# Performance work log

Measured on AMD Instinct MI355X. Metric: run time of the kernel, lower is better.

The kernel has to match this reference:

```python
"""Hybrid bidirectional encoder trunk (2 layers) with parallel head groups.

Each layer: RMSNorm -> one combined input projection whose columns are split
between a multi-scale centred pooling mixer (4 channel groups, windows 2/4/8/16)
and a bidirectional order-2 Hyena long-convolution mixer -> concatenated
group outputs -> one output projection -> residual; then RMSNorm -> SwiGLU
FFN -> residual. 16 learned meta tokens are prepended before layer 1 and
dropped after the final RMSNorm.

Inputs:  x_prompt (BATCH, SEQ, D_MODEL), x_sample (DEC_BATCH, DEC_SEQ, D_MODEL),
         weights (leading DEPTH axis for per-layer arrays).
Outputs: (y_prompt (BATCH, SEQ, D_MODEL), y_sample (DEC_BATCH, DEC_SEQ, D_MODEL)).
"""
import math
import jax, jax.numpy as jnp
from jax import lax

D_MODEL = 2048
BATCH = 4
SEQ = 4096
DEPTH = 2
DEC_BATCH = 2
DEC_SEQ = 8192

N_META = 16
POOL_WIDTH = D_MODEL // 2
POOL_WINDOWS = (2, 4, 8, 16)
N_POOL_GROUPS = len(POOL_WINDOWS)
POOL_GROUP = POOL_WIDTH // N_POOL_GROUPS
HYENA_WIDTH = D_MODEL - POOL_WIDTH
HYENA_ORDER = 2
N_HYENA_PROJ = HYENA_ORDER + 1
SHORT_CONV = 3
FILTER_EMB = 33
FILTER_BANDS = (FILTER_EMB - 1) // 2
FILTER_WIDTH = 64
N_DIRS = 2
DECAY_TARGET = 1e-2
FAST_DECAY_PCT = 0.3
SLOW_DECAY_PCT = 1.5
IN_WIDTH = POOL_WIDTH + N_HYENA_PROJ * HYENA_WIDTH
FILTER_OUT = HYENA_ORDER * N_DIRS * HYENA_WIDTH
D_FF = -(-8 * D_MODEL // (3 * 256)) * 256
EPS = 1e-6


def rmsnorm(x, g):
    x32 = x.astype(jnp.float32)
    y = x32 * lax.rsqrt(jnp.mean(x32 * x32, axis=-1, keepdims=True) + EPS)
    return (y * g.astype(jnp.float32)).astype(x.dtype)


def pool_mixer(u, pool_w, pool_scale):
    B, L, C = u.shape
    u32 = u.astype(jnp.float32)
    cs = jnp.concatenate([jnp.zeros((B, 1, C), jnp.float32), jnp.cumsum(u32, axis=1)], axis=1)
    pos = jnp.arange(L)
    outs = []
    for g, w in enumerate(POOL_WINDOWS):
        lo = jnp.clip(pos - w // 2, 0, L)
        hi = jnp.clip(pos + w // 2, 0, L)
        csg = cs[..., g * POOL_GROUP:(g + 1) * POOL_GROUP]
        cnt = (hi - lo).astype(jnp.float32)[None, :, None]
        mean = (jnp.take(csg, hi, axis=1) - jnp.take(csg, lo, axis=1)) / cnt
        outs.append(mean - u32[..., g * POOL_GROUP:(g + 1) * POOL_GROUP])
    d = jnp.stack(outs, axis=2)
    y = jnp.einsum('blgc,gcd->blgd', d, pool_w.astype(jnp.float32)).reshape(B, L, C)
    return (y * pool_scale.astype(jnp.float32)).astype(u.dtype)


def short_conv(u, w, b):
    up = jnp.pad(u, ((0, 0), (1, 1), (0, 0)))
    return up[:, :-2] * w[0] + up[:, 1:-1] * w[1] + up[:, 2:] * w[2] + b


def hyena_filters(L, w1, b1, w2, b2, w3, b3, freq, w4):
    f32 = jnp.float32
    n = jnp.arange(L, dtype=f32)
    t = n / (L - 1)
    ang = (2.0 * math.pi / L) * n[:, None] * jnp.linspace(1e-4, FILTER_BANDS - 1, FILTER_BANDS, dtype=f32)[None, :]
    z = jnp.concatenate([t[:, None], jnp.cos(ang), -jnp.sin(ang)], axis=-1)
    fr = freq.astype(f32)
    h = jnp.sin(fr * (z @ w1.astype(f32) + b1.astype(f32)))
    h = jnp.sin(fr * (h @ w2.astype(f32) + b2.astype(f32)))
    h = jnp.sin(fr * (h @ w3.astype(f32) + b3.astype(f32)))
    k = (h @ w4.astype(f32)).reshape(L, HYENA_ORDER, N_DIRS, HYENA_WIDTH)
    deltas = jnp.linspace(math.log(DECAY_TARGET) / SLOW_DECAY_PCT,
                          math.log(DECAY_TARGET) / FAST_DECAY_PCT, HYENA_WIDTH, dtype=f32)
    decay = jnp.exp(-t[:, None] * jnp.abs(deltas)[None, :])
    return k * decay[:, None, None, :]


def long_conv(u, kf, kb, skip):
    B, L, C = u.shape
    u32 = u.astype(jnp.float32)
    kfull = jnp.concatenate([kf, jnp.zeros((1, C), jnp.float32), kb[:0:-1]], axis=0)
    U = jnp.fft.rfft(u32, n=2 * L, axis=1)
    K = jnp.fft.rfft(kfull, n=2 * L, axis=0)
    y = jnp.fft.irfft(U * K[None], n=2 * L, axis=1)[:, :L]
    return (y + u32 * skip.astype(jnp.float32)).astype(u.dtype)


def hyena_mixer(u, conv_w, conv_b, w1, b1, w2, b2, w3, b3, freq, w4, skip):
    L = u.shape[1]
    uc = short_conv(u, conv_w, conv_b)
    v, x1, x2 = jnp.split(uc, N_HYENA_PROJ, axis=-1)
    k = hyena_filters(L, w1, b1, w2, b2, w3, b3, freq, w4)
    z = x1 * long_conv(v, k[:, 0, 0], k[:, 0, 1], skip[0])
    return x2 * long_conv(z, k[:, 1, 0], k[:, 1, 1], skip[1])


def trunk(x, meta_tokens, norm1_g, in_proj, pool_w, pool_scale, hy_conv_w, hy_conv_b,
          flt_w1, flt_b1, flt_w2, flt_b2, flt_w3, flt_b3, flt_freq, flt_w4, hy_skip,
          out_proj, norm2_g, w_gate, w_up, w_down, final_g):
    B = x.shape[0]
    meta = jnp.broadcast_to(meta_tokens[None].astype(x.dtype), (B, N_META, D_MODEL))
    h = jnp.concatenate([meta, x], axis=1)
    for l in range(DEPTH):
        hn = rmsnorm(h, norm1_g[l])
        proj = hn @ in_proj[l]
        a = pool_mixer(proj[..., :POOL_WIDTH], pool_w[l], pool_scale[l])
        b = hyena_mixer(proj[..., POOL_WIDTH:], hy_conv_w[l], hy_conv_b[l],
                        flt_w1[l], flt_b1[l], flt_w2[l], flt_b2[l], flt_w3[l], flt_b3[l],
                        flt_freq[l], flt_w4[l], hy_skip[l])
        h = h + jnp.concatenate([a, b], axis=-1) @ out_proj[l]
        hn = rmsnorm(h, norm2_g[l])
        h = h + (jax.nn.silu(hn @ w_gate[l]) * (hn @ w_up[l])) @ w_down[l]
    return rmsnorm(h, final_g)[:, N_META:]


def setup_inputs(seed: int = 0) -> dict:
    key = jax.random.key(seed)
    ks = jax.random.split(key, 32)
    f32 = jnp.float32
    nrm = lambda k, shape, s: jax.random.normal(k, shape, f32) * s
    return {
        'x_prompt': nrm(ks[0], (BATCH, SEQ, D_MODEL), 1.0),
        'x_sample': nrm(ks[1], (DEC_BATCH, DEC_SEQ, D_MODEL), 1.0),
        'meta_tokens': nrm(ks[2], (N_META, D_MODEL), 1.0),
        'norm1_g': 1.0 + nrm(ks[3], (DEPTH, D_MODEL), 0.02),
        'in_proj': nrm(ks[4], (DEPTH, D_MODEL, IN_WIDTH), D_MODEL ** -0.5),
        'pool_w': nrm(ks[5], (DEPTH, N_POOL_GROUPS, POOL_GROUP, POOL_GROUP), POOL_GROUP ** -0.5),
        'pool_scale': 1.0 + nrm(ks[6], (DEPTH, POOL_WIDTH), 0.02),
        'hy_conv_w': nrm(ks[7], (DEPTH, SHORT_CONV, N_HYENA_PROJ * HYENA_WIDTH), SHORT_CONV ** -0.5),
        'hy_conv_b': nrm(ks[8], (DEPTH, N_HYENA_PROJ * HYENA_WIDTH), 0.02),
        'flt_w1': nrm(ks[9], (DEPTH, FILTER_EMB, FILTER_WIDTH), FILTER_EMB ** -0.5),
        'flt_b1': nrm(ks[10], (DEPTH, FILTER_WIDTH), 0.02),
        'flt_w2': nrm(ks[11], (DEPTH, FILTER_WIDTH, FILTER_WIDTH), FILTER_WIDTH ** -0.5),
        'flt_b2': nrm(ks[12], (DEPTH, FILTER_WIDTH), 0.02),
        'flt_w3': nrm(ks[13], (DEPTH, FILTER_WIDTH, FILTER_WIDTH), FILTER_WIDTH ** -0.5),
        'flt_b3': nrm(ks[14], (DEPTH, FILTER_WIDTH), 0.02),
        'flt_freq': 1.0 + nrm(ks[15], (DEPTH, FILTER_WIDTH), 0.02),
        'flt_w4': nrm(ks[16], (DEPTH, FILTER_WIDTH, FILTER_OUT), 0.05 * FILTER_WIDTH ** -0.5),
        'hy_skip': nrm(ks[17], (DEPTH, HYENA_ORDER, HYENA_WIDTH), 0.1),
        'out_proj': nrm(ks[18], (DEPTH, D_MODEL, D_MODEL), D_MODEL ** -0.5),
        'norm2_g': 1.0 + nrm(ks[19], (DEPTH, D_MODEL), 0.02),
        'w_gate': nrm(ks[20], (DEPTH, D_MODEL, D_FF), D_MODEL ** -0.5),
        'w_up': nrm(ks[21], (DEPTH, D_MODEL, D_FF), D_MODEL ** -0.5),
        'w_down': nrm(ks[22], (DEPTH, D_FF, D_MODEL), D_FF ** -0.5),
        'final_g': 1.0 + nrm(ks[23], (D_MODEL,), 0.02),
    }


def reference(x_prompt, x_sample, meta_tokens, norm1_g, in_proj, pool_w, pool_scale,
              hy_conv_w, hy_conv_b, flt_w1, flt_b1, flt_w2, flt_b2, flt_w3, flt_b3,
              flt_freq, flt_w4, hy_skip, out_proj, norm2_g, w_gate, w_up, w_down, final_g):
    y_prompt = trunk(x_prompt, meta_tokens, norm1_g, in_proj, pool_w, pool_scale, hy_conv_w, hy_conv_b,
                     flt_w1, flt_b1, flt_w2, flt_b2, flt_w3, flt_b3, flt_freq, flt_w4, hy_skip,
                     out_proj, norm2_g, w_gate, w_up, w_down, final_g)
    y_sample = trunk(x_sample, meta_tokens, norm1_g, in_proj, pool_w, pool_scale, hy_conv_w, hy_conv_b,
                     flt_w1, flt_b1, flt_w2, flt_b2, flt_w3, flt_b3, flt_freq, flt_w4, hy_skip,
                     out_proj, norm2_g, w_gate, w_up, w_down, final_g)
    return (y_prompt, y_sample)
```

## Files before the change

kernel.hip:

```cpp
#include <hip/hip_runtime.h>
#include <hip/hip_cooperative_groups.h>
#include <cstdio>
namespace cg = cooperative_groups;

#ifndef PHMASK
#define PHMASK 511
#endif
#ifndef SUB
#define SUB 7
#endif
#ifndef REPMASK
#define REPMASK 0
#endif
#ifndef HYREP
#define HYREP 1
#endif
#ifndef MEGA
#define MEGA 1
#endif

#define LAS __attribute__((address_space(3)))
typedef unsigned short bf16_t;
typedef short bf16x8 __attribute__((ext_vector_type(8)));
typedef float f32x4 __attribute__((ext_vector_type(4)));
// ... 233 lines not shown
                    for (int n = 0; n < 2; ++n) acc[a][b][m][n] = (f32x4){0.f, 0.f, 0.f, 0.f};
        cur = nxt; cA = nA; cB = nB; ++ui;
    }
    PG8_WAIT_V(0);
    if (wr == 0) PG8_BAR;
    PG8_BAR;
#undef PG8_SA
#undef PG8_SB
#undef PG8_STAGE
#undef PG8_LDA
#undef PG8_LDB
#undef PG8_MMA
#undef PG8_WAIT_V
#undef PG8_WAIT_L
#undef PG8_BAR
#undef PG8_SCHED
}
}

__device__ __forceinline__ void norm_rows(const DP& p, int mode, const float* gain) {
    const int lane = p.tid & 63, gw = p.bid * 8 + (p.tid >> 6), nw = p.nb * 8;
    float* tail = (float*)(p.ws_() + WS_TAIL); bf16_t* hn = (bf16_t*)(p.ws_() + WS_XA);
    const int nrows = (mode == 2) ? TREAL : TP;
    f32x4 g[8];
#pragma unroll
    for (int j = 0; j < 8; ++j) g[j] = *(const f32x4*)(gain + 4 * (lane + 64 * j));
    for (int r = gw; r < nrows; r += nw) {
        if (r >= TTOK) {
#pragma unroll
            for (int j = 0; j < 8; ++j) { *(u32x2*)(hn + (size_t)r * DM + 4 * (lane + 64 * j)) = (u32x2){0u, 0u};
                if (mode == 0) *(f32x4*)(tail + (size_t)(r - TREAL) * DM + 4 * (lane + 64 * j)) = (f32x4){0.f, 0.f, 0.f, 0.f}; }
            continue;
        }
        float* hrow = (r < TREAL) ? p.out_() + (size_t)r * DM : tail + (size_t)(r - TREAL) * DM;
        const float* src = hrow;
        if (mode == 0) src = (r < 16384) ? p.in_(0) + (size_t)r * DM : (r < TREAL) ? p.in_(1) + (size_t)(r - 16384) * DM : p.in_(2) + (size_t)((r - TREAL) & 15) * DM;
        f32x4 v[8]; float ss = 0.f;
#pragma unroll
        for (int j = 0; j < 8; ++j) { v[j] = *(const f32x4*)(src + 4 * (lane + 64 * j)); ss += v[j][0] * v[j][0] + v[j][1] * v[j][1] + v[j][2] * v[j][2] + v[j][3] * v[j][3]; }
        ss = wave_sum(ss);
        const float rstd = 1.0f / sqrtf(ss * (1.0f / DM) + EPSN);
#pragma unroll
        for (int j = 0; j < 8; ++j) {
            const f32x4 o = v[j] * rstd * g[j];
            if (mode == 0) *(f32x4*)(hrow + 4 * (lane + 64 * j)) = v[j];
            if (mode == 2) *(f32x4*)(hrow + 4 * (lane + 64 * j)) = o;
            else { u32x2 w; w.x = cvt_pk_bf16(o[0], o[1]); w.y = cvt_pk_bf16(o[2], o[3]); *(u32x2*)(hn + (size_t)r * DM + 4 * (lane + 64 * j)) = w; }
        }
    }
}

__device__ __forceinline__ void transpose_cvt(const DP& p, LAS unsigned char* lds, const float* src, int K, int N, bf16_t* dst, int ldd, int koff, int mode) {
    LAS float* tile = (LAS float*)lds;
    const int tid = p.tid, nkt = K / 64, nnt = N / 64;
    for (int t = p.bid; t < nkt * nnt; t += p.nb) {
        const int k0 = (t / nnt) * 64, n0 = (t % nnt) * 64;
#pragma unroll
        for (int it = 0; it < 2; ++it) { const int e = tid + it * 512, kk = e >> 4, n4 = e & 15;
            const f32x4 v = *(const f32x4*)(src + (size_t)(k0 + kk) * N + n0 + 4 * n4);
            tile[kk * 65 + 4 * n4 + 0] = v[0]; tile[kk * 65 + 4 * n4 + 1] = v[1]; tile[kk * 65 + 4 * n4 + 2] = v[2]; tile[kk * 65 + 4 * n4 + 3] = v[3]; }
        __syncthreads();
        { const int nn = tid >> 3, k8 = tid & 7; float f[8];
#pragma unroll
          for (int j = 0; j < 8; ++j) f[j] = tile[(8 * k8 + j) * 65 + nn];
          const int n = n0 + nn; const int drow = (mode == 0) ? n : ((n >> 7) * 256 + (n & 127) + (mode == 2 ? 128 : 0));
          u32x4 w; w.x = cvt_pk_bf16(f[0], f[1]); w.y = cvt_pk_bf16(f[2], f[3]); w.z = cvt_pk_bf16(f[4], f[5]); w.w = cvt_pk_bf16(f[6], f[7]);
          *(u32x4*)(dst + (size_t)drow * ldd + koff + k0 + 8 * k8) = w; }
        __syncthreads();
    }
}
__device__ __forceinline__ void fold_pool(const DP& p, const float* pw, const float* sc, const float* wo, bf16_t* dst) {
    const int tid = p.tid;
    for (int it = p.bid; it < 512; it += p.nb) {
        const int g = it >> 7, c8 = (it >> 2) & 31, n = (it & 3) * 512 + tid;
        float acc[8];
#pragma unroll
        for (int e = 0; e < 8; ++e) acc[e] = 0.f;
        const float* pwr = pw + (size_t)(g * 256 + c8 * 8) * 256;
        for (int d = 0; d < 256; ++d) {
            const float wv = wo[(size_t)(g * 256 + d) * DM + n] * sc[g * 256 + d];
#pragma unroll
            for (int e = 0; e < 8; ++e) acc[e] += pwr[e * 256 + d] * wv;
        }
        u32x4 w; w.x = cvt_pk_bf16(acc[0], acc[1]); w.y = cvt_pk_bf16(acc[2], acc[3]); w.z = cvt_pk_bf16(acc[4], acc[5]); w.w = cvt_pk_bf16(acc[6], acc[7]);
        *(u32x4*)(dst + (size_t)n * DM + g * 256 + c8 * 8) = w;
    }
}
__device__ __forceinline__ void prep_weights(const DP& p, LAS unsigned char* lds, int l) {
    transpose_cvt(p, lds, p.in_(4) + (size_t)l * DM * 4096, DM, 4096, (bf16_t*)(p.ws_() + WS_WIN), DM, 0, 0);
    transpose_cvt(p, lds, p.in_(18) + (size_t)l * DM * DM + (size_t)1024 * DM, 1024, DM, (bf16_t*)(p.ws_() + WS_WOUT), DM, 1024, 0);
    transpose_cvt(p, lds, p.in_(20) + (size_t)l * DM * DFF, DM, DFF, (bf16_t*)(p.ws_() + WS_WGU), DM, 0, 1);
    transpose_cvt(p, lds, p.in_(21) + (size_t)l * DM * DFF, DM, DFF, (bf16_t*)(p.ws_() + WS_WGU), DM, 0, 2);
    transpose_cvt(p, lds, p.in_(22) + (size_t)l * DFF * DM, DFF, DM, (bf16_t*)(p.ws_() + WS_WDN), DFF, 0, 0);
    fold_pool(p, p.in_(5) + (size_t)l * 4 * 256 * 256, p.in_(6) + (size_t)l * 1024, p.in_(18) + (size_t)l * DM * DM, (bf16_t*)(p.ws_() + WS_WOUT));
    { const float* w4 = p.in_(16) + (size_t)l * 64 * 4096; float* w4t = (float*)(p.ws_() + WS_W4T);
      for (int i = p.bid * NTHREADS + p.tid; i < 4096 * 64; i += p.nb * NTHREADS) w4t[i] = w4[(size_t)(i & 63) * 4096 + (i >> 6)]; }
}

__device__ __forceinline__ void mlp_layer(LAS float* hl, int lane, int nin, const float* w, const float* b, const float* fr) {
    float acc[64];
#pragma unroll
    for (int j = 0; j < 64; ++j) acc[j] = b[j];
#pragma unroll 1
    for (int i = 0; i < nin; ++i) {
        const float hv = hl[i * 64 + lane];
#pragma unroll
        for (int j = 0; j < 64; ++j) acc[j] += hv * w[i * 64 + j];
    }
#pragma unroll
    for (int j = 0; j < 64; ++j) hl[j * 64 + lane] = __sinf(fr[j] * acc[j]);
}
__device__ __forceinline__ void filter_h3(const DP& p, LAS unsigned char* lds, int l) {
    const int lane = p.tid & 63, wv = __builtin_amdgcn_readfirstlane(p.tid >> 6), gw = __builtin_amdgcn_readfirstlane(p.bid * 8 + (p.tid >> 6)), nw = p.nb * 8;
    const float* w1 = p.in_(9) + (size_t)l * 33 * 64; const float* b1 = p.in_(10) + l * 64;
    const float* w2 = p.in_(11) + (size_t)l * 64 * 64; const float* b2 = p.in_(12) + l * 64;
    const float* w3 = p.in_(13) + (size_t)l * 64 * 64; const float* b3 = p.in_(14) + l * 64;
    const float* fr = p.in_(15) + l * 64;
    float* h3 = (float*)(p.ws_() + WS_H3);
    LAS float* hl = (LAS float*)lds + wv * 4096;
    for (int item = gw; item < 129 + 65; item += nw) {
        const int tr = item < 129 ? 1 : 0, tile = tr ? item : item - 129, L = tr ? 8208 : 4112;
        const int n = tile * 64 + lane; const bool valid = n < L;
        const float nf = (float)n, t = nf / (float)(L - 1);
        hl[lane] = t;
#pragma unroll
        for (int b = 0; b < 16; ++b) { const float band = 1e-4f + (float)b * ((15.0f - 1e-4f) / 15.0f);
            const float ang = (6.283185307179586f / (float)L) * nf * band; hl[(1 + b) * 64 + lane] = __cosf(ang); hl[(17 + b) * 64 + lane] = -__sinf(ang); }
        mlp_layer(hl, lane, 33, w1, b1, fr);
        mlp_layer(hl, lane, 64, w2, b2, fr);
        mlp_layer(hl, lane, 64, w3, b3, fr);
        if (valid) { float* o = h3 + (size_t)((tr ? 0 : 8208) + n) * 64;
#pragma unroll
            for (int j = 0; j < 16; ++j) *(f32x4*)(o + 4 * j) = (f32x4){hl[(4 * j) * 64 + lane], hl[(4 * j + 1) * 64 + lane], hl[(4 * j + 2) * 64 + lane], hl[(4 * j + 3) * 64 + lane]}; }
    }
}
__device__ __forceinline__ bf16x8 cvt8(const f32x4 a, const f32x4 b) { u32x4 o; o.x = cvt_pk_bf16(a[0], a[1]); o.y = cvt_pk_bf16(a[2], a[3]); o.z = cvt_pk_bf16(b[0], b[1]); o.w = cvt_pk_bf16(b[2], b[3]); return __builtin_bit_cast(bf16x8, o); }
__device__ __forceinline__ void filter_gen(const DP& p, LAS unsigned char* lds, int l) {
    const int lane = p.tid & 63, wv = __builtin_amdgcn_readfirstlane(p.tid >> 6), gw = __builtin_amdgcn_readfirstlane(p.bid * 8 + (p.tid >> 6)), nw = p.nb * 8;
    const float* w4t = (const float*)(p.ws_() + WS_W4T); const float* h3 = (const float*)(p.ws_() + WS_H3);
    const float* skip = p.in_(17) + (size_t)l * 2 * 1024;
    LAS bf16_t* S = (LAS bf16_t*)(lds + wv * 8448);
    const int col = lane & 31, hh = lane >> 5;
    constexpr int NS = 2 * 65 * 8, NPI = 2 * 33 * 8;
    for (int item = gw; item < NS + NPI; item += nw) {
        const int tr = item < NS ? 1 : 0, it2 = tr ? item : item - NS;
        const int L = tr ? 8208 : 4112, GL = 2 * L;
        const int part = it2 & 7, bd = it2 >> 3, dir = bd & 1, b = bd >> 1, o = part >> 2, ct0 = (part & 3) * 8;
        const int nbase = 128 * b + dir;
        const float invL1 = 1.0f / (float)(L - 1);
        bf16x8 A[4][4];
#pragma unroll
        for (int r = 0; r < 4; ++r) {
            int n = nbase + 32 * r + col; n = n < L ? n : L - 1;
            const float* hr = h3 + (size_t)((tr ? 0 : 8208) + n) * 64 + 8 * hh;
#pragma unroll
            for (int s4 = 0; s4 < 4; ++s4) A[r][s4] = cvt8(*(const f32x4*)(hr + 16 * s4), *(const f32x4*)(hr + 16 * s4 + 4));
        }
        bf16_t* gbase = (bf16_t*)(p.ws_() + (tr ? WS_GFS : WS_GFP)) + (size_t)o * 1024 * GL;
        const int ebase = dir ? L + 128 * b : L - 128 * b - 128;
#pragma unroll 1
        for (int ct = 0; ct < 8; ++ct) {
            const int c = (ct0 + ct) * 32 + col;
            const float* wr = w4t + (size_t)(o * 2048 + dir * 1024 + c) * 64 + 8 * hh;
            bf16x8 Bf[4];
#pragma unroll
            for (int s4 = 0; s4 < 4; ++s4) Bf[s4] = cvt8(*(const f32x4*)(wr + 16 * s4), *(const f32x4*)(wr + 16 * s4 + 4));
            const float d0 = -3.0701134573253946f, d1 = -15.350567286626973f;
            const float kc = -fabsf(d0 + (float)c * ((d1 - d0) / 1023.0f)) * 1.4426950408889634f;
            const float sk = skip[o * 1024 + c];
#pragma unroll
            for (int r = 0; r < 4; ++r) {
                f32x16 acc;
#pragma unroll
                for (int i = 0; i < 16; ++i) acc[i] = 0.f;
#pragma unroll
                for (int s4 = 0; s4 < 4; ++s4) acc = __builtin_amdgcn_mfma_f32_32x32x16_bf16(A[r][s4], Bf[s4], acc, 0, 0, 0);
#pragma unroll
                for (int q = 0; q < 4; ++q) {
                    const int nl0 = 32 * r + 8 * q + 4 * hh;
                    float v[4];
#pragma unroll
                    for (int e = 0; e < 4; ++e) { const int n = nbase + nl0 + e; const float t = (float)n * invL1;
                        v[e] = acc[4 * q + e] * __builtin_amdgcn_exp2f(t * kc); }
                    if (r == 0 && q == 0) v[0] += (nbase + nl0 == 0 && dir == 0) ? sk : 0.f;
                    u32x2 w;
                    if (dir) { w.x = cvt_pk_bf16(v[0], v[1]); w.y = cvt_pk_bf16(v[2], v[3]); *(LAS u32x2*)(S + col * 132 + nl0) = w; }
                    else     { w.x = cvt_pk_bf16(v[3], v[2]); w.y = cvt_pk_bf16(v[1], v[0]); *(LAS u32x2*)(S + col * 132 + 124 - nl0) = w; }
                }
            }
#pragma unroll
            for (int u = 0; u < 8; ++u) {
// ... 30 lines not shown
            const float inv = 1.0f / (float)(hi - lo);
            const int row = seq_row(sq, pp);
            const u32x4 v = *(const u32x4*)(Pc + (size_t)row * 1024);
            u32x4 w;
            w.x = cvt_pk_bf16(s[0] * inv - bflo(v.x), s[1] * inv - bfhi(v.x)); w.y = cvt_pk_bf16(s[2] * inv - bflo(v.y), s[3] * inv - bfhi(v.y));
            w.z = cvt_pk_bf16(s[4] * inv - bflo(v.z), s[5] * inv - bfhi(v.z)); w.w = cvt_pk_bf16(s[6] * inv - bflo(v.w), s[7] * inv - bfhi(v.w));
            *(u32x4*)(mix + (size_t)row * DM + 8 * c8) = w;
            if (pp + hw < L) pool_acc(s, *(const u32x4*)(Pc + (size_t)seq_row(sq, pp + hw) * 1024), 1.0f);
            if (pp - hw >= 0) pool_acc(s, *(const u32x4*)(Pc + (size_t)seq_row(sq, pp - hw) * 1024), -1.0f);
        }
    }
}

constexpr int HYH_U = 0, HYH_FB = 35840, HYH_ZB = HYH_FB + 33280, HYH_RED = HYH_ZB + 512, HYH_SIZE = HYH_RED + 1024;
static_assert(2 * HYH_SIZE <= LDS_BYTES, "hyena LDS");
constexpr int FPAD = 176;
template <int TR> struct HG;
template <> struct HG<1> { static constexpr int L = 8208, B = 2, NSB = 16, BSE = 8720, NIN = 513, SQ0 = 4; };
template <> struct HG<0> { static constexpr int L = 4112, B = 4, NSB = 8,  BSE = 4416, NIN = 257, SQ0 = 0; };
__device__ __forceinline__ int uphys(int q) { return q + 8 * (q >> 7); }

struct ARaw { u32x2 w01, w23, w45; };
__device__ __forceinline__ ARaw hy_raw_a(const LAS unsigned char* p8) { ARaw r; r.w01 = *(const LAS u32x2*)p8; r.w23 = *(const LAS u32x2*)(p8 + 8); r.w45 = *(const LAS u32x2*)(p8 + 16); return r; }
__device__ __forceinline__ bf16x8 hy_fin_a(const ARaw& r, bool dsel, unsigned bsh) {
    const unsigned s0 = dsel ? r.w01.y : r.w01.x, s1 = dsel ? r.w23.x : r.w01.y, s2 = dsel ? r.w23.y : r.w23.x, s3 = dsel ? r.w45.x : r.w23.y, s4 = dsel ? r.w45.y : r.w45.x;
    u32x4 o; o.x = __builtin_amdgcn_alignbit(s1, s0, bsh); o.y = __builtin_amdgcn_alignbit(s2, s1, bsh); o.z = __builtin_amdgcn_alignbit(s3, s2, bsh); o.w = __builtin_amdgcn_alignbit(s4, s3, bsh);
    return __builtin_bit_cast(bf16x8, o);
}
template <int TR>
__device__ __forceinline__ void hy_conv(LAS unsigned char* hl, int wq, int lane, f32x16 (&acc)[4]) {
    typedef HG<TR> G;
    const LAS unsigned char* Ub = hl + HYH_U; const LAS unsigned char* FBb = hl + HYH_FB;
    asm volatile("" : "+v"(lane));
    const int n = lane & 31, h = lane >> 5;
    const int sbi = n % G::NSB, beta = n / G::NSB, sb0 = wq * G::NSB;
    const int abase = FPAD + (G::L - 1) - n + 8 * h;
    const int ab2 = 2 * abase, ab8 = ab2 & ~7; const bool dsel = (ab2 & 4) != 0; const unsigned bsh = (ab2 & 2) ? 16u : 0u;
    constexpr int KS = (G::L - 16) / 16 + 8 * (G::NSB - 1) + 1, NIT = (KS + 1) / 2, NOUT = (NIT + 3) / 4;
    const int dlo = 128 * sb0 - (G::L - 16);
    constexpr int MMAX = (G::L - 16) / 128;
#pragma unroll
    for (int r = 0; r < 4; ++r)
#pragma unroll
        for (int i = 0; i < 16; ++i) acc[r][i] = 0.f;
    bf16x8 qe[4], qo[4];
#pragma unroll
    for (int r = 0; r < 4; ++r) { qe[r] = hy_fin_a(hy_raw_a(FBb + (ab8 - 2 * (dlo + 32 * r))), dsel, bsh); qo[r] = hy_fin_a(hy_raw_a(FBb + (ab8 - 2 * (dlo + 16 + 32 * r))), dsel, bsh); }
    const int ub2 = 2 * (beta * G::BSE + 8 * h);
    int M = sbi + MMAX;
    const LAS unsigned char* zb = hl + HYH_ZB + 256;
#define HY_PB(MM, first) ({ const bool v_ = (first) ? ((unsigned)(MM) <= (unsigned)MMAX) : ((unsigned)((MM) - 1) < (unsigned)MMAX); v_ ? (Ub + ub2 + 272 * (MM)) : zb; })
    const LAS unsigned char* pb0 = HY_PB(M, true); const LAS unsigned char* pb1 = HY_PB(M, false);
    bf16x8 be = *(const LAS bf16x8*)pb0, bo = *(const LAS bf16x8*)(pb1 - 2 * (16 + 8));
    const LAS unsigned char* pa = FBb + (ab8 - 2 * (dlo + 128));
    ARaw rac = hy_raw_a(pa), rbc = hy_raw_a(pa - 32);
#pragma unroll 1
    for (int I = 0; I < NOUT; ++I) {
        const LAS unsigned char* pn0 = HY_PB(M - 1, true); const LAS unsigned char* pn1 = HY_PB(M - 1, false);
#pragma unroll
        for (int j = 0; j < 4; ++j) {
            const ARaw ran = hy_raw_a(pa - 64 * (j + 1)), rbn = hy_raw_a(pa - 64 * (j + 1) - 32);
            bf16x8 nbe, nbo;
            if (j < 3) { nbe = *(const LAS bf16x8*)(pb1 - 2 * (32 * (j + 1) + 8)); nbo = *(const LAS bf16x8*)(pb1 - 2 * (32 * (j + 1) + 16 + 8)); }
            else       { nbe = *(const LAS bf16x8*)pn0;                            nbo = *(const LAS bf16x8*)(pn1 - 2 * (16 + 8)); }
#pragma unroll
            for (int r = 0; r < 4; ++r) acc[r] = __builtin_amdgcn_mfma_f32_32x32x16_bf16(qe[(j + r) & 3], be, acc[r], 0, 0, 0);
#pragma unroll
            for (int r = 0; r < 4; ++r) acc[r] = __builtin_amdgcn_mfma_f32_32x32x16_bf16(qo[(j + r) & 3], bo, acc[r], 0, 0, 0);
            qe[j] = hy_fin_a(rac, dsel, bsh); qo[j] = hy_fin_a(rbc, dsel, bsh);
            rac = ran; rbc = rbn; be = nbe; bo = nbo;
        }
        pa -= 256; pb0 = pn0; pb1 = pn1; --M;
    }
#undef HY_PB
    {
        f32x16 at;
#pragma unroll
        for (int i = 0; i < 16; ++i) at[i] = 0.f;
        constexpr int MS = (G::NIN + 3) / 4;
        const int m0 = wq * MS, m1 = (m0 + MS < G::NIN) ? m0 + MS : G::NIN;
        const bool colv = n < G::B;
        const int ut2 = 2 * ((colv ? n : 0) * G::BSE + 8 * h);
#pragma unroll 2
        for (int m = m0; m < m1; ++m) {
            const int d = (G::L - 16) - 16 * m;
            const bf16x8 a = hy_fin_a(hy_raw_a(FBb + (ab8 - 2 * d)), dsel, bsh);
            const bf16x8 b = *(const LAS bf16x8*)(colv ? Ub + ut2 + 2 * (16 * m + 8 * ((16 * m) >> 7)) : zb);
            at = __builtin_amdgcn_mfma_f32_32x32x16_bf16(a, b, at, 0, 0, 0);
        }
        LAS float* RED = (LAS float*)(hl + HYH_RED);
        if (colv) {
#pragma unroll
            for (int i = 0; i < 8; ++i) { const int arow = (i & 3) + 8 * (i >> 2) + 4 * h; RED[(wq * 16 + arow) * 4 + n] = at[i]; }
        }
    }
}
template <int TR>
__device__ __forceinline__ void hy_load_stream(const DP& p, LAS unsigned char* hl, int lt, int l, int k, int c, bool toU) {
    typedef HG<TR> G;
    asm volatile("" : "+v"(lt));
    const int ch = k * 1024 + c;
    const float* cw = p.in_(7) + (size_t)l * 3 * 3072; const float* cb = p.in_(8) + (size_t)l * 3072;
    const float w0 = cw[ch], w1 = cw[3072 + ch], w2 = cw[2 * 3072 + ch], bb = cb[ch];
    const bf16_t* src = (const bf16_t*)(p.ws_() + WS_UT) + (size_t)ch * TP;
    LAS bf16_t* U = (LAS bf16_t*)(hl + HYH_U); LAS bf16_t* X = (LAS bf16_t*)(hl + HYH_FB);
    constexpr int nch = G::L / 8, NCH = G::B * nch, NI = (NCH + 255) / 256;
    constexpr int GB = 3;
#pragma unroll
    for (int g0 = 0; g0 < NI; g0 += GB) {
        u32x4 v[GB]; unsigned short xl[GB], xr[GB];
#pragma unroll
        for (int i = 0; i < GB; ++i) {
            int idx = lt + 256 * (g0 + i); idx = idx < NCH ? idx : NCH - 1;
            const int b = idx / nch, q = idx - b * nch, p0 = 8 * q, sq = G::SQ0 + b;
            const int moff = TREAL + 16 * sq, roff = seq_rbase(sq);
            const int off = p0 < 16 ? moff + p0 : roff + p0 - 16;
            v[i] = *(const u32x4*)(src + off);
            xl[i] = src[p0 == 0 ? off : (p0 == 16 ? moff + 15 : off - 1)];
            xr[i] = src[p0 + 8 >= G::L ? off : (p0 + 8 == 16 ? roff : off + 8)];
        }
#pragma unroll
        for (int i = 0; i < GB; ++i) {
            const int idx = lt + 256 * (g0 + i);
            if (g0 + i < NI && idx < NCH) {
                const int b = idx / nch, q = idx - b * nch, p0 = 8 * q;
                float x[10];
                x[0] = (p0 == 0) ? 0.f : bf2f(xl[i]);
                x[9] = (p0 + 8 >= G::L) ? 0.f : bf2f(xr[i]);
                x[1] = bflo(v[i].x); x[2] = bfhi(v[i].x); x[3] = bflo(v[i].y); x[4] = bfhi(v[i].y); x[5] = bflo(v[i].z); x[6] = bfhi(v[i].z); x[7] = bflo(v[i].w); x[8] = bfhi(v[i].w);
                float y[8];
#pragma unroll
                for (int j = 0; j < 8; ++j) y[j] = w0 * x[j] + w1 * x[j + 1] + w2 * x[j + 2] + bb;
                u32x4 w; w.x = cvt_pk_bf16(y[0], y[1]); w.y = cvt_pk_bf16(y[2], y[3]); w.z = cvt_pk_bf16(y[4], y[5]); w.w = cvt_pk_bf16(y[6], y[7]);
                LAS bf16_t* dst = toU ? U + b * G::BSE + uphys(p0) : X + b * G::L + p0;
                *(LAS u32x4*)dst = w;
            }
// ... 35 lines not shown
        __syncthreads();
        { int ln = lane; asm volatile("" : "+v"(ln)); const int n = ln & 31, hh = ln >> 5, sbi = n % G::NSB, beta = n / G::NSB, sb = wq * G::NSB + sbi;
#pragma unroll
        for (int r = 0; r < 4; ++r)
#pragma unroll
            for (int qd = 0; qd < 4; ++qd) {
                const int t0 = 128 * sb + 32 * r + 8 * qd + 4 * hh;
                const u32x2 xv = *(const LAS u32x2*)(X + beta * G::L + t0);
                u32x2 w; w.x = cvt_pk_bf16(bflo(xv.x) * acc[r][4 * qd], bfhi(xv.x) * acc[r][4 * qd + 1]); w.y = cvt_pk_bf16(bflo(xv.y) * acc[r][4 * qd + 2], bfhi(xv.y) * acc[r][4 * qd + 3]);
                *(LAS u32x2*)(U + beta * G::BSE + uphys(t0)) = w;
            }
        }
        if (lt < 16 * G::B) { const int a = lt & 15, b = lt >> 4; float y = 0.f;
#pragma unroll
            for (int w = 0; w < 4; ++w) y += RED[(w * 16 + a) * 4 + b];
            const int t = (G::L - 16) + a;
            U[b * G::BSE + uphys(t)] = f2bf(bf2f(X[b * G::L + t]) * y); }
        __syncthreads();
        hy_load_filter<TR>(p, hl, lt, 1, c);
        __syncthreads();
        hy_conv<TR>(hl, wq, lane, acc);
        __syncthreads();
        hy_load_stream<TR>(p, hl, lt, l, 2, c, false);
        __syncthreads();
        bf16_t* orow = UT + (size_t)c * TP;
        { int ln = lane; asm volatile("" : "+v"(ln)); const int n = ln & 31, hh = ln >> 5, sbi = n % G::NSB, beta = n / G::NSB, sb = wq * G::NSB + sbi;
#pragma unroll
        for (int r = 0; r < 4; ++r)
#pragma unroll
            for (int qd = 0; qd < 4; ++qd) {
                const int t0 = 128 * sb + 32 * r + 8 * qd + 4 * hh;
                const u32x2 xv = *(const LAS u32x2*)(X + beta * G::L + t0);
                u32x2 w; w.x = cvt_pk_bf16(bflo(xv.x) * acc[r][4 * qd], bfhi(xv.x) * acc[r][4 * qd + 1]); w.y = cvt_pk_bf16(bflo(xv.y) * acc[r][4 * qd + 2], bfhi(xv.y) * acc[r][4 * qd + 3]);
                *(u32x2*)(orow + seq_row(G::SQ0 + beta, t0)) = w;
            }
        }
        if (lt < 16 * G::B) { const int a = lt & 15, b = lt >> 4; float y = 0.f;
#pragma unroll
            for (int w = 0; w < 4; ++w) y += RED[(w * 16 + a) * 4 + b];
            const int t = (G::L - 16) + a;
            orow[seq_row(G::SQ0 + b, t)] = f2bf(bf2f(X[b * G::L + t]) * y); }
        __syncthreads();
    }
}
__device__ __forceinline__ void hyena_phase(const DP& p, LAS unsigned char* lds, int l) {
    const int Gd = p.nb, bx = p.bid;
    const int vcu = (Gd % 8 == 0) ? (bx % 8) * (Gd / 8) + bx / 8 : bx;
    hy_items<1>(p, lds, l, vcu);
    hy_items<0>(p, lds, l, vcu);
}
__device__ __forceinline__ void hyena_transpose(const DP& p, LAS unsigned char* lds) {
    const bf16_t* UT = (const bf16_t*)(p.ws_() + WS_UT); bf16_t* mix = (bf16_t*)(p.ws_() + WS_XA);
    LAS bf16_t* tile = (LAS bf16_t*)lds;
    const int tid = p.tid;
    for (int t = p.bid; t < 16 * (TP / 64); t += p.nb) {
        const int c0 = (t & 15) * 64, t0 = (t >> 4) * 64;
        { const int cc = tid >> 3, t8 = tid & 7;
          *(LAS u32x4*)(tile + cc * 72 + 8 * t8) = *(const u32x4*)(UT + (size_t)(c0 + cc) * TP + t0 + 8 * t8); }
        __syncthreads();
        { const int tt = tid >> 3, c8 = tid & 7; unsigned w[4];
#pragma unroll
          for (int j = 0; j < 4; ++j) w[j] = (unsigned)tile[(8 * c8 + 2 * j) * 72 + tt] | ((unsigned)tile[(8 * c8 + 2 * j + 1) * 72 + tt] << 16);
          *(u32x4*)(mix + (size_t)(t0 + tt) * DM + 1024 + c0 + 8 * c8) = (u32x4){w[0], w[1], w[2], w[3]}; }
        __syncthreads();
    }
}

#define XB_TMO      128
#define XB_XCNT(j)  (256  + 64 * (j))
#define XB_XSUB(j)  (1280 + 64 * (j))
#define XB_XGEN(j)  (2304 + 64 * (j))
#define XB_TOP      3328
#define XB_TOPGEN   3392
#define XCD_BAR_WORDS 3456
#define XB_SPIN_CAP (1u << 18)
__device__ __forceinline__ unsigned xb_ld(unsigned* p)              { return __hip_atomic_load(p, __ATOMIC_RELAXED, __HIP_MEMORY_SCOPE_AGENT); }
__device__ __forceinline__ unsigned xb_add(unsigned* p, unsigned v) { return __hip_atomic_fetch_add(p, v, __ATOMIC_RELAXED, __HIP_MEMORY_SCOPE_AGENT); }
__device__ __forceinline__ unsigned xb_xcc_id() { return (unsigned)__builtin_amdgcn_s_getreg((3 << 11) | 20) & 0xFu; }
#define XB_SPIN(cond, bar) do { unsigned _sp = 0; while (cond) { __builtin_amdgcn_s_sleep(1); \
    if ((++_sp & 255u) == 0u) { if (xb_ld(&(bar)[XB_TMO])) break; if (_sp > XB_SPIN_CAP) { atomicAdd(&(bar)[XB_TMO], 1u); break; } } } } while (0)
__device__ __forceinline__ void xcd_barrier_complete(unsigned* bar, unsigned x, unsigned G, unsigned& nloc, unsigned& nx) {
    unsigned sum, cnt, mine, sp = 0u;
    for (;;) {
        sum = 0u; cnt = 0u; mine = 0u;
#pragma unroll
        for (unsigned j = 0; j < 16; ++j) { const unsigned c = xb_ld(&bar[XB_XCNT(j)]); sum += c; cnt += (c > 0u) ? 1u : 0u; mine = (j == x) ? c : mine; }
        if (sum == G) break;
        __builtin_amdgcn_s_sleep(1);
        if ((++sp & 255u) == 0u) { if (xb_ld(&bar[XB_TMO])) break; if (sp > XB_SPIN_CAP) { atomicAdd(&bar[XB_TMO], 1u); break; } }
    }
    nloc = mine > 0u ? mine : 1u; nx = cnt > 0u ? cnt : 1u;
}
__device__ __forceinline__ void xcd_barrier(unsigned* bar, unsigned x, volatile LAS unsigned* st, unsigned G, int tid) {
    asm volatile("s_waitcnt vmcnt(0)" ::: "memory");
    __syncthreads();
    if (tid == 0) {
        __builtin_amdgcn_s_waitcnt(0);
        unsigned nloc = st[0], nx = st[1];
        if (nloc == 0u) { xcd_barrier_complete(bar, x, G, nloc, nx); st[0] = nloc; st[1] = nx; }
        const unsigned old = xb_add(&bar[XB_XSUB(x)], 1u);
        const unsigned gen = old / nloc;
        if (old + 1u == (gen + 1u) * nloc) {
            __builtin_amdgcn_fence(__ATOMIC_RELEASE, "agent");
            asm volatile("s_waitcnt vmcnt(0)" ::: "memory");
            const unsigned og = xb_add(&bar[XB_TOP], 1u);
            const unsigned tg = og / nx;
            if (og + 1u == (tg + 1u) * nx) xb_add(&bar[XB_TOPGEN], 1u);
            else XB_SPIN(xb_ld(&bar[XB_TOPGEN]) == tg, bar);
            __builtin_amdgcn_fence(__ATOMIC_ACQUIRE, "agent");
            xb_add(&bar[XB_XGEN(x)], 1u);
            asm volatile("s_waitcnt vmcnt(0)" ::: "memory");
        } else {
            XB_SPIN(xb_ld(&bar[XB_XGEN(x)]) == gen, bar);
            __builtin_amdgcn_fence(__ATOMIC_ACQUIRE, "agent");
            asm volatile("s_waitcnt vmcnt(0)" ::: "memory");
        }
    }
    __syncthreads();
}

constexpr int NPHASES = 17;
__device__ __forceinline__ void run_phase(const DP& p, LAS unsigned char* lds, int ph) {
    const int l = (ph == 0) ? 0 : (ph - 1) / 8, jj = (ph - 1) % 8, k = (ph == 0) ? 0 : (jj < 2 ? jj + 1 : (jj == 2 ? 8 : jj));
    const int G = p.nb, cbx = p.bid;
    bf16_t* XA = (bf16_t*)(p.ws_() + WS_XA);
    switch (k) {
#if (PHMASK >> 0) & 1
    case 0: {
#if SUB & 1
        norm_rows(p, 0, p.in_(3));
#endif
#if SUB & 2
        prep_weights(p, lds, 0);
#endif
#if SUB & 4
        __syncthreads(); filter_h3(p, lds, 0);
#endif
    } break;
#endif
#if (PHMASK >> 1) & 1
    case 1: {
        pg8::Prob p0{XA, (const bf16_t*)(p.ws_() + WS_WIN), TP / 256, 4};
        pg8::Prob p1{(const bf16_t*)(p.ws_() + WS_WIN) + (size_t)1024 * DM, XA, 12, TP / 256};
        pg8::Sched2 S; S.init(p0, p1, DM, G, cbx);
        pg8::EpiStore E{{(bf16_t*)(p.ws_() + WS_P), (bf16_t*)(p.ws_() + WS_UT)}, {1024, TP}};
#ifndef NOG1
        pg8::gemm_phase<pg8::EpiStore, pg8::Sched2>(p, lds, S, E);
#endif
#ifndef NOFG
        __syncthreads(); filter_gen(p, lds, l);
#endif
    } break;
#endif
#if (PHMASK >> 2) & 1
    case 2: {
#ifndef NOHY
        hyena_phase(p, lds, l);
#endif
#ifndef NOPOOL
        pool_window(p);
#endif
    } break;
#endif
#if (PHMASK >> 8) & 1
    case 8: hyena_transpose(p, lds); break;
#endif
#if (PHMASK >> 3) & 1
    case 3: {
        pg8::Prob p0{XA, (const bf16_t*)(p.ws_() + WS_WOUT), TREAL / 256, DM / 256};
        pg8::Prob p1{XA, XA, 0, 0};
        pg8::Sched2 S; S.init(p0, p1, DM, G, cbx);
        pg8::EpiResid E{p.out_(), (float*)(p.ws_() + WS_TAIL)};
        pg8::gemm_phase<pg8::EpiResid, pg8::Sched2>(p, lds, S, E);
        if (l == 0) {
            pg8::SchedSplit S2{XA, (const bf16_t*)(p.ws_() + WS_WOUT), DM / 256, 8, 256, DM, G, cbx};
            pg8::EpiResidAtomic E2{(float*)(p.ws_() + WS_TAIL)};
            pg8::gemm_phase<pg8::EpiResidAtomic, pg8::SchedSplit>(p, lds, S2, E2);
        }
    } break;
#endif
#if (PHMASK >> 4) & 1
    case 4: norm_rows(p, 1, p.in_(19) + (size_t)l * DM); break;
#endif
#if (PHMASK >> 5) & 1
    case 5: {
        pg8::Prob p0{XA, (const bf16_t*)(p.ws_() + WS_WGU), l == 0 ? TP / 256 : TREAL / 256, 2 * DFF / 256};
        pg8::Prob p1{XA, XA, 0, 0};
        pg8::Sched2 S; S.init(p0, p1, DM, G, cbx);
        pg8::EpiSwiGLU E{(bf16_t*)(p.ws_() + WS_HID)};
        pg8::gemm_phase<pg8::EpiSwiGLU, pg8::Sched2>(p, lds, S, E);
    } break;
#endif
#if (PHMASK >> 6) & 1
    case 6: {
        pg8::Prob p0{(const bf16_t*)(p.ws_() + WS_HID), (const bf16_t*)(p.ws_() + WS_WDN), TREAL / 256, DM / 256};
        pg8::Prob p1{XA, XA, 0, 0};
        pg8::Sched2 S; S.init(p0, p1, DFF, G, cbx);
        pg8::EpiResid E{p.out_(), (float*)(p.ws_() + WS_TAIL)};
        pg8::gemm_phase<pg8::EpiResid, pg8::Sched2>(p, lds, S, E);
        if (l == 0) {
            pg8::SchedSplit S2{(const bf16_t*)(p.ws_() + WS_HID), (const bf16_t*)(p.ws_() + WS_WDN), DM / 256, 11, 512, DFF, G, cbx};
            pg8::EpiResidAtomic E2{(float*)(p.ws_() + WS_TAIL)};
            pg8::gemm_phase<pg8::EpiResidAtomic, pg8::SchedSplit>(p, lds, S2, E2);
        }
    } break;
#endif
#if (PHMASK >> 7) & 1
    case 7: {
        if (l == 0) { norm_rows(p, 1, p.in_(3) + DM); prep_weights(p, lds, 1); __syncthreads(); filter_h3(p, lds, 1); }
        else norm_rows(p, 2, p.in_(23));
    } break;
#endif
    }
}

__global__ void __launch_bounds__(NTHREADS, 2) mega_fwd(Params pk, int ph_lo, int ph_hi) {
    DP p;
    extern __shared__ __attribute__((aligned(16))) unsigned char lds_raw[];
    LAS unsigned char* lds = (LAS unsigned char*)lds_raw;
    cg::grid_group grid = cg::this_grid();
    volatile LAS unsigned* xst = (volatile LAS unsigned*)(lds + (LDS_BYTES - 16));
    if (threadIdx.x == 0) { xst[0] = 0u; xst[1] = 0u; }
    __syncthreads();
    unsigned* xbar = (unsigned*)(pk.ws + WS_BAR);
    const unsigned xcc = xb_xcc_id();
    if (threadIdx.x == 0) (void)xb_add(&xbar[XB_XCNT(xcc)], 1u);
    const int wave_s = __builtin_amdgcn_readfirstlane(threadIdx.x >> 6);
    for (int ph = ph_lo; ph < ph_hi; ++ph) {
        { kseg_t ks = (kseg_t)__builtin_amdgcn_kernarg_segment_ptr(); unsigned z0 = 0u; asm volatile("" : "+s"(z0));
          int t = wave_s * 64 + (int)__builtin_amdgcn_mbcnt_hi(~0u, __builtin_amdgcn_mbcnt_lo(~0u, z0)), b = blockIdx.x, n = gridDim.x;
          asm volatile("" : "+s"(ks), "+v"(t), "+s"(b), "+s"(n));
          p.ks = ks; p.tid = t; p.bid = b; p.nb = n; }
        run_phase(p, lds, ph);
#if REPMASK
        { const int j2 = (ph - 1) % 8, kk = (ph == 0) ? 0 : (j2 < 2 ? j2 + 1 : (j2 == 2 ? 8 : j2));
          if (((REPMASK >> kk) & 1) && ph != 16) { grid.sync(); run_phase(p, lds, ph); } }
#endif
        if (ph + 1 < ph_hi) {
            if (ph == ph_lo) grid.sync();
            else xcd_barrier(xbar, xcc, xst, gridDim.x, p.tid);
        }
    }
}

extern "C" void kernel_launch(void* const* d_in, const int* in_sizes, int n_in, void* d_out, int out_size, void* d_ws, size_t ws_size, hipStream_t stream) {
    static int grid = 0;
    if (grid == 0) {
        if (n_in != 24 || ws_size < WS_END) { fprintf(stderr, "kernel_launch: need 24 inputs and %zu bytes of workspace (got %d, %zu)\n", (size_t)WS_END, n_in, ws_size); grid = -1; return; }
        int dev = 0, cus = 0, per_cu = 0;
        hipGetDevice(&dev);
        hipDeviceGetAttribute(&cus, hipDeviceAttributeMultiprocessorCount, dev);
        if (hipFuncSetAttribute((const void*)mega_fwd, hipFuncAttributeMaxDynamicSharedMemorySize, LDS_BYTES) != hipSuccess) { fprintf(stderr, "hipFuncSetAttribute failed\n"); grid = -1; return; }
        hipOccupancyMaxActiveBlocksPerMultiprocessor(&per_cu, (const void*)mega_fwd, NTHREADS, LDS_BYTES);
        if (per_cu < 1) per_cu = 1;
        (void)hipGetLastError();
        grid = cus;
// ... 16 lines not shown
```

Measured before the change: 9.145 ms.

## Batch transposes, hand-schedule hyena LDS reads, skip blocks in filter_gen

Both transpose routines now process four tiles per iteration, issuing all global loads before the LDS writes so there is more memory-level parallelism and fewer barriers. The hyena inner loop replaces the software-pipelined A reads with inline-asm ds_read instructions using immediate offsets and an explicit lgkmcnt wait. A tail loop's unroll factor goes from 2 to 4. filter_gen leaves the first 16 blocks idle when the grid has 256 blocks, and opaque asm copies of the thread id are used to stop the compiler from hoisting or merging work across phases. These changes are meant to cut load latency and address arithmetic, at the cost of more LDS use, more registers and fragile hand-scheduled waits.

```diff
diff --git a/kernel.hip b/kernel.hip
--- a/kernel.hip
+++ b/kernel.hip
@@ -309,20 +309,27 @@
 
 __device__ __forceinline__ void transpose_cvt(const DP& p, LAS unsigned char* lds, const float* src, int K, int N, bf16_t* dst, int ldd, int koff, int mode) {
     LAS float* tile = (LAS float*)lds;
-    const int tid = p.tid, nkt = K / 64, nnt = N / 64;
-    for (int t = p.bid; t < nkt * nnt; t += p.nb) {
-        const int k0 = (t / nnt) * 64, n0 = (t % nnt) * 64;
-#pragma unroll
-        for (int it = 0; it < 2; ++it) { const int e = tid + it * 512, kk = e >> 4, n4 = e & 15;
-            const f32x4 v = *(const f32x4*)(src + (size_t)(k0 + kk) * N + n0 + 4 * n4);
-            tile[kk * 65 + 4 * n4 + 0] = v[0]; tile[kk * 65 + 4 * n4 + 1] = v[1]; tile[kk * 65 + 4 * n4 + 2] = v[2]; tile[kk * 65 + 4 * n4 + 3] = v[3]; }
-        __syncthreads();
-        { const int nn = tid >> 3, k8 = tid & 7; float f[8];
-#pragma unroll
-          for (int j = 0; j < 8; ++j) f[j] = tile[(8 * k8 + j) * 65 + nn];
-          const int n = n0 + nn; const int drow = (mode == 0) ? n : ((n >> 7) * 256 + (n & 127) + (mode == 2 ? 128 : 0));
-          u32x4 w; w.x = cvt_pk_bf16(f[0], f[1]); w.y = cvt_pk_bf16(f[2], f[3]); w.z = cvt_pk_bf16(f[4], f[5]); w.w = cvt_pk_bf16(f[6], f[7]);
-          *(u32x4*)(dst + (size_t)drow * ldd + koff + k0 + 8 * k8) = w; }
+    const int tid = p.tid, nkt = K / 64, nnt = N / 64, ntile = nkt * nnt;
+    for (int t0 = p.bid * 4; t0 < ntile; t0 += p.nb * 4) {
+        f32x4 v[4][2];
+#pragma unroll
+        for (int u = 0; u < 4; ++u) { const int t = (t0 + u < ntile) ? t0 + u : ntile - 1; const int k0 = (t / nnt) * 64, n0 = (t % nnt) * 64;
+#pragma unroll
+            for (int it = 0; it < 2; ++it) { const int e = tid + it * 512, kk = e >> 4, n4 = e & 15; v[u][it] = *(const f32x4*)(src + (size_t)(k0 + kk) * N + n0 + 4 * n4); } }
+#pragma unroll
+        for (int u = 0; u < 4; ++u)
+#pragma unroll
+            for (int it = 0; it < 2; ++it) { const int e = tid + it * 512, kk = e >> 4, n4 = e & 15; LAS float* tp = tile + u * 4160 + kk * 65 + 4 * n4;
+                tp[0] = v[u][it][0]; tp[1] = v[u][it][1]; tp[2] = v[u][it][2]; tp[3] = v[u][it][3]; }
+        __syncthreads();
+#pragma unroll
+        for (int u = 0; u < 4; ++u) if (t0 + u < ntile) { const int t = t0 + u, k0 = (t / nnt) * 64, n0 = (t % nnt) * 64;
+            const int nn = tid >> 3, k8 = tid & 7; float f[8];
+#pragma unroll
+            for (int j = 0; j < 8; ++j) f[j] = tile[u * 4160 + (8 * k8 + j) * 65 + nn];
+            const int n = n0 + nn; const int drow = (mode == 0) ? n : ((n >> 7) * 256 + (n & 127) + (mode == 2 ? 128 : 0));
+            u32x4 w; w.x = cvt_pk_bf16(f[0], f[1]); w.y = cvt_pk_bf16(f[2], f[3]); w.z = cvt_pk_bf16(f[4], f[5]); w.w = cvt_pk_bf16(f[6], f[7]);
+            *(u32x4*)(dst + (size_t)drow * ldd + koff + k0 + 8 * k8) = w; }
         __syncthreads();
     }
 }
@@ -393,7 +400,9 @@
 }
 __device__ __forceinline__ bf16x8 cvt8(const f32x4 a, const f32x4 b) { u32x4 o; o.x = cvt_pk_bf16(a[0], a[1]); o.y = cvt_pk_bf16(a[2], a[3]); o.z = cvt_pk_bf16(b[0], b[1]); o.w = cvt_pk_bf16(b[2], b[3]); return __builtin_bit_cast(bf16x8, o); }
 __device__ __forceinline__ void filter_gen(const DP& p, LAS unsigned char* lds, int l) {
-    const int lane = p.tid & 63, wv = __builtin_amdgcn_readfirstlane(p.tid >> 6), gw = __builtin_amdgcn_readfirstlane(p.bid * 8 + (p.tid >> 6)), nw = p.nb * 8;
+    const int skipb = (p.nb == 256) ? 16 : 0;
+    if (p.bid < skipb) return;
+    const int lane = p.tid & 63, wv = __builtin_amdgcn_readfirstlane(p.tid >> 6), gw = __builtin_amdgcn_readfirstlane((p.bid - skipb) * 8 + (p.tid >> 6)), nw = (p.nb - skipb) * 8;
     const float* w4t = (const float*)(p.ws_() + WS_W4T); const float* h3 = (const float*)(p.ws_() + WS_H3);
     const float* skip = p.in_(17) + (size_t)l * 2 * 1024;
     LAS bf16_t* S = (LAS bf16_t*)(lds + wv * 8448);
@@ -530,26 +539,32 @@
 #define HY_PB(MM, first) ({ const bool v_ = (first) ? ((unsigned)(MM) <= (unsigned)MMAX) : ((unsigned)((MM) - 1) < (unsigned)MMAX); v_ ? (Ub + ub2 + 272 * (MM)) : zb; })
     const LAS unsigned char* pb0 = HY_PB(M, true); const LAS unsigned char* pb1 = HY_PB(M, false);
     bf16x8 be = *(const LAS bf16x8*)pb0, bo = *(const LAS bf16x8*)(pb1 - 2 * (16 + 8));
-    const LAS unsigned char* pa = FBb + (ab8 - 2 * (dlo + 128));
-    ARaw rac = hy_raw_a(pa), rbc = hy_raw_a(pa - 32);
+    unsigned pa = (unsigned)(size_t)(FBb + (ab8 - 2 * (dlo + 128))) - 320u;
+#define HY_DSR64(dst, addr, off)  asm volatile("ds_read_b64 %0, %1 offset:%2"  : "=v"(dst) : "v"(addr), "n"(off))
+#define HY_DSR128(dst, addr, off) asm volatile("ds_read_b128 %0, %1 offset:%2" : "=v"(dst) : "v"(addr), "n"(off))
 #pragma unroll 1
     for (int I = 0; I < NOUT; ++I) {
         const LAS unsigned char* pn0 = HY_PB(M - 1, true); const LAS unsigned char* pn1 = HY_PB(M - 1, false);
+        const unsigned b1a = (unsigned)(size_t)pb1 - 256u, n0a = (unsigned)(size_t)pn0, n1a = (unsigned)(size_t)pn1 - 256u;
 #pragma unroll
         for (int j = 0; j < 4; ++j) {
-            const ARaw ran = hy_raw_a(pa - 64 * (j + 1)), rbn = hy_raw_a(pa - 64 * (j + 1) - 32);
-            bf16x8 nbe, nbo;
-            if (j < 3) { nbe = *(const LAS bf16x8*)(pb1 - 2 * (32 * (j + 1) + 8)); nbo = *(const LAS bf16x8*)(pb1 - 2 * (32 * (j + 1) + 16 + 8)); }
-            else       { nbe = *(const LAS bf16x8*)pn0;                            nbo = *(const LAS bf16x8*)(pn1 - 2 * (16 + 8)); }
+            ARaw ra, rb; bf16x8 nbe, nbo;
+            HY_DSR64(ra.w01, pa, 320 - 64 * j);      HY_DSR64(ra.w23, pa, 320 - 64 * j + 8);      HY_DSR64(ra.w45, pa, 320 - 64 * j + 16);
+            HY_DSR64(rb.w01, pa, 320 - 64 * j - 32); HY_DSR64(rb.w23, pa, 320 - 64 * j - 32 + 8); HY_DSR64(rb.w45, pa, 320 - 64 * j - 32 + 16);
+            if (j < 3) { HY_DSR128(nbe, b1a, 256 - 2 * (32 * (j + 1) + 8)); HY_DSR128(nbo, b1a, 256 - 2 * (32 * (j + 1) + 16 + 8)); }
+            else       { HY_DSR128(nbe, n0a, 0);                            HY_DSR128(nbo, n1a, 256 - 2 * (16 + 8)); }
 #pragma unroll
             for (int r = 0; r < 4; ++r) acc[r] = __builtin_amdgcn_mfma_f32_32x32x16_bf16(qe[(j + r) & 3], be, acc[r], 0, 0, 0);
 #pragma unroll
             for (int r = 0; r < 4; ++r) acc[r] = __builtin_amdgcn_mfma_f32_32x32x16_bf16(qo[(j + r) & 3], bo, acc[r], 0, 0, 0);
-            qe[j] = hy_fin_a(rac, dsel, bsh); qo[j] = hy_fin_a(rbc, dsel, bsh);
-            rac = ran; rbc = rbn; be = nbe; bo = nbo;
-        }
-        pa -= 256; pb0 = pn0; pb1 = pn1; --M;
-    }
+            asm volatile("s_waitcnt lgkmcnt(0)" : "+v"(ra.w01), "+v"(ra.w23), "+v"(ra.w45), "+v"(rb.w01), "+v"(rb.w23), "+v"(rb.w45), "+v"(nbe), "+v"(nbo), "+v"(acc[0]), "+v"(acc[1]), "+v"(acc[2]), "+v"(acc[3]));
+            qe[j] = hy_fin_a(ra, dsel, bsh); qo[j] = hy_fin_a(rb, dsel, bsh);
+            be = nbe; bo = nbo;
+        }
+        pa -= 256u; pb0 = pn0; pb1 = pn1; --M;
+    }
+#undef HY_DSR64
+#undef HY_DSR128
 #undef HY_PB
     {
         f32x16 at;
@@ -559,7 +574,7 @@
         const int m0 = wq * MS, m1 = (m0 + MS < G::NIN) ? m0 + MS : G::NIN;
         const bool colv = n < G::B;
         const int ut2 = 2 * ((colv ? n : 0) * G::BSE + 8 * h);
-#pragma unroll 2
+#pragma unroll 4
         for (int m = m0; m < m1; ++m) {
             const int d = (G::L - 16) - 16 * m;
             const bf16x8 a = hy_fin_a(hy_raw_a(FBb + (ab8 - 2 * d)), dsel, bsh);
@@ -701,16 +716,21 @@
 __device__ __forceinline__ void hyena_transpose(const DP& p, LAS unsigned char* lds) {
     const bf16_t* UT = (const bf16_t*)(p.ws_() + WS_UT); bf16_t* mix = (bf16_t*)(p.ws_() + WS_XA);
     LAS bf16_t* tile = (LAS bf16_t*)lds;
-    const int tid = p.tid;
-    for (int t = p.bid; t < 16 * (TP / 64); t += p.nb) {
-        const int c0 = (t & 15) * 64, t0 = (t >> 4) * 64;
-        { const int cc = tid >> 3, t8 = tid & 7;
-          *(LAS u32x4*)(tile + cc * 72 + 8 * t8) = *(const u32x4*)(UT + (size_t)(c0 + cc) * TP + t0 + 8 * t8); }
-        __syncthreads();
-        { const int tt = tid >> 3, c8 = tid & 7; unsigned w[4];
-#pragma unroll
-          for (int j = 0; j < 4; ++j) w[j] = (unsigned)tile[(8 * c8 + 2 * j) * 72 + tt] | ((unsigned)tile[(8 * c8 + 2 * j + 1) * 72 + tt] << 16);
-          *(u32x4*)(mix + (size_t)(t0 + tt) * DM + 1024 + c0 + 8 * c8) = (u32x4){w[0], w[1], w[2], w[3]}; }
+    const int tid = p.tid, ntile = 16 * (TP / 64);
+    for (int t0 = p.bid * 4; t0 < ntile; t0 += p.nb * 4) {
+        u32x4 v[4];
+#pragma unroll
+        for (int u = 0; u < 4; ++u) { const int t = (t0 + u < ntile) ? t0 + u : ntile - 1; const int c0 = (t & 15) * 64, tk0 = (t >> 4) * 64, cc = tid >> 3, t8 = tid & 7;
+            v[u] = *(const u32x4*)(UT + (size_t)(c0 + cc) * TP + tk0 + 8 * t8); }
+#pragma unroll
+        for (int u = 0; u < 4; ++u) { const int cc = tid >> 3, t8 = tid & 7; *(LAS u32x4*)(tile + u * 4608 + cc * 72 + 8 * t8) = v[u]; }
+        __syncthreads();
+#pragma unroll
+        for (int u = 0; u < 4; ++u) if (t0 + u < ntile) { const int t = t0 + u, c0 = (t & 15) * 64, tk0 = (t >> 4) * 64;
+            const int tt = tid >> 3, c8 = tid & 7; unsigned w[4];
+#pragma unroll
+            for (int j = 0; j < 4; ++j) w[j] = (unsigned)tile[u * 4608 + (8 * c8 + 2 * j) * 72 + tt] | ((unsigned)tile[u * 4608 + (8 * c8 + 2 * j + 1) * 72 + tt] << 16);
+            *(u32x4*)(mix + (size_t)(tk0 + tt) * DM + 1024 + c0 + 8 * c8) = (u32x4){w[0], w[1], w[2], w[3]}; }
         __syncthreads();
     }
 }
@@ -797,7 +817,8 @@
         pg8::gemm_phase<pg8::EpiStore, pg8::Sched2>(p, lds, S, E);
 #endif
 #ifndef NOFG
-        __syncthreads(); filter_gen(p, lds, l);
+        { DP p2 = p; asm volatile("" : "+v"(p2.tid));
+          __syncthreads(); filter_gen(p2, lds, l); }
 #endif
     } break;
 #endif
@@ -824,7 +845,8 @@
         if (l == 0) {
             pg8::SchedSplit S2{XA, (const bf16_t*)(p.ws_() + WS_WOUT), DM / 256, 8, 256, DM, G, cbx};
             pg8::EpiResidAtomic E2{(float*)(p.ws_() + WS_TAIL)};
-            pg8::gemm_phase<pg8::EpiResidAtomic, pg8::SchedSplit>(p, lds, S2, E2);
+            DP p2 = p; asm volatile("" : "+v"(p2.tid));
+            pg8::gemm_phase<pg8::EpiResidAtomic, pg8::SchedSplit>(p2, lds, S2, E2);
         }
     } break;
 #endif
@@ -850,7 +872,8 @@
         if (l == 0) {
             pg8::SchedSplit S2{(const bf16_t*)(p.ws_() + WS_HID), (const bf16_t*)(p.ws_() + WS_WDN), DM / 256, 11, 512, DFF, G, cbx};
             pg8::EpiResidAtomic E2{(float*)(p.ws_() + WS_TAIL)};
-            pg8::gemm_phase<pg8::EpiResidAtomic, pg8::SchedSplit>(p, lds, S2, E2);
+            DP p2 = p; asm volatile("" : "+v"(p2.tid));
+            pg8::gemm_phase<pg8::EpiResidAtomic, pg8::SchedSplit>(p2, lds, S2, E2);
         }
     } break;
 #endif
```

Measured after the change: 9.014 ms. Within noise of the previous version (-1.4%).
